# Kernel optimization log

Hardware: AMD Instinct MI355X
Metric: run time of the kernel (lower is better)

The kernel has to match this reference:

```python
"""Hybrid bidirectional encoder trunk: 2 layers of parallel head groups
(short gated convolution mixer + bidirectional multi-scale retention in chunkwise
recurrent form) sharing one combined input projection and one output projection,
followed by a gated ConvFFN channel mixer; pre-RMSNorm, plain residuals, final RMSNorm.

Inputs:  x (BATCH, SEQ, D_MODEL) float32, positions (BATCH, SEQ) int32, parameters.
Output:  (BATCH, SEQ, D_MODEL).
"""
import jax, jax.numpy as jnp
from jax import lax
import numpy as np

D_MODEL = 4096
BATCH = 4
SEQ = 4096
DEPTH = 2

MIX_WIDTH = D_MODEL
CONV_WIDTH = MIX_WIDTH // 2
CONV_GROUPS = 16
RET_WIDTH = MIX_WIDTH - CONV_WIDTH
RET_HEADS = 8
RET_HEAD_DIM = RET_WIDTH // RET_HEADS
CHUNK = 128
SHORT_CONV = 3
D_FF = 256 * ((8 * D_MODEL // 3 + 255) // 256)
ROPE_BASE = 10000.0
EPS = 1e-6
IN_COLS = 3 * CONV_WIDTH + 4 * RET_WIDTH


def rmsnorm(x, g):
    xf = x.astype(jnp.float32)
    y = xf * lax.rsqrt(jnp.mean(xf * xf, axis=-1, keepdims=True) + EPS)
    return (y * g.astype(jnp.float32)).astype(x.dtype)


def dwconv3(x, w, b):
    xp = jnp.pad(x, ((0, 0), (1, 1), (0, 0)))
    return xp[:, :-2] * w[0] + xp[:, 1:-1] * w[1] + xp[:, 2:] * w[2] + b


def rotary(t, cos, sin):
    t1, t2 = jnp.split(t, 2, axis=-1)
    return jnp.concatenate([t1 * cos - t2 * sin, t2 * cos + t1 * sin], axis=-1)


def bidir_retention(q, k, v, log_gamma):
    """Chunkwise-recurrent bidirectional retention.
    o_n = sum_{m<=n} gf^(n-m) q_n.k_m v_m + sum_{m>n} gb^(m-n) q_n.k_m v_m
    q,k,v (B,S,H,D); log_gamma (2,H) float32 (forward, backward). Returns (B,S,H,D)."""
    b, s, h, d = q.shape
    n = s // CHUNK

    def chunks(t):
        return t.reshape(b, n, CHUNK, h, d).transpose(0, 3, 1, 2, 4)

    q, k, v = chunks(q), chunks(k), chunks(v)
    lf = log_gamma[0][:, None]
    lb = log_gamma[1][:, None]
    pos = jnp.arange(CHUNK, dtype=jnp.float32)
    rel = pos[:, None] - pos[None, :]
    dec = jnp.where(rel >= 0,
                    jnp.exp(lf[:, :, None] * jnp.maximum(rel, 0.0)),
                    jnp.exp(lb[:, :, None] * jnp.maximum(-rel, 0.0)))
    scores = jnp.einsum('bhnid,bhnjd->bhnij', q, k) * dec[None, :, None]
    o = jnp.einsum('bhnij,bhnje->bhnie', scores, v)
    wk_f = jnp.exp(lf * (CHUNK - 1 - pos))
    wk_b = jnp.exp(lb * pos)
    kv_f = jnp.einsum('bhncd,bhnce->bhnde', k * wk_f[None, :, None, :, None], v)
    kv_b = jnp.einsum('bhncd,bhnce->bhnde', k * wk_b[None, :, None, :, None], v)
    g_chunk_f = jnp.exp(lf * CHUNK)[None, :, :, None]
    g_chunk_b = jnp.exp(lb * CHUNK)[None, :, :, None]

    def step_f(state, kv):
        return state * g_chunk_f + kv, state

    def step_b(state, kv):
        return state * g_chunk_b + kv, state

    zeros = jnp.zeros(kv_f.shape[:2] + kv_f.shape[3:], kv_f.dtype)
    _, state_f = lax.scan(step_f, zeros, jnp.moveaxis(kv_f, 2, 0))
    _, state_b = lax.scan(step_b, zeros, jnp.moveaxis(kv_b, 2, 0), reverse=True)
    state_f = jnp.moveaxis(state_f, 0, 2)
    state_b = jnp.moveaxis(state_b, 0, 2)
    wq_f = jnp.exp(lf * (pos + 1.0))[None, :, None, :, None]
    wq_b = jnp.exp(lb * (CHUNK - pos))[None, :, None, :, None]
    o = o + wq_f * jnp.einsum('bhnid,bhnde->bhnie', q, state_f) \
          + wq_b * jnp.einsum('bhnid,bhnde->bhnie', q, state_b)
    return o.transpose(0, 2, 3, 1, 4).reshape(b, s, h, d)


def setup_inputs(seed: int = 0) -> dict:
    key = jax.random.key(seed)
    ks = jax.random.split(key, 18)
    f32 = jnp.float32
    nrm = lambda k, shape, scale: jax.random.normal(k, shape, f32) * scale
    base_logit = jnp.asarray(np.log(2.0 ** (5 + np.arange(RET_HEADS)) - 1.0), f32)
    return {
        "x": nrm(ks[0], (BATCH, SEQ, D_MODEL), 1.0),
        "positions": jnp.broadcast_to(jnp.arange(SEQ, dtype=jnp.int32), (BATCH, SEQ)),
        "norm1_g": 1.0 + nrm(ks[1], (DEPTH, D_MODEL), 0.02),
        "w_in": nrm(ks[2], (DEPTH, D_MODEL, IN_COLS), D_MODEL ** -0.5),
        "conv_a_w": nrm(ks[3], (DEPTH, SHORT_CONV, CONV_WIDTH), SHORT_CONV ** -0.5),
        "conv_a_b": nrm(ks[4], (DEPTH, CONV_WIDTH), 0.02),
        "beta_a": 1.0 + nrm(ks[5], (DEPTH, CONV_WIDTH), 0.02),
        "ret_decay_logit": base_logit + nrm(ks[6], (DEPTH, 2, RET_HEADS), 0.05),
        "ret_gn_g": 1.0 + nrm(ks[7], (DEPTH, RET_WIDTH), 0.02),
        "w_out": nrm(ks[8], (DEPTH, MIX_WIDTH, D_MODEL), MIX_WIDTH ** -0.5),
        "norm2_g": 1.0 + nrm(ks[9], (DEPTH, D_MODEL), 0.02),
        "w_gate": nrm(ks[10], (DEPTH, D_MODEL, D_FF), D_MODEL ** -0.5),
        "w_up": nrm(ks[11], (DEPTH, D_MODEL, D_FF), D_MODEL ** -0.5),
        "ffn_conv_w": nrm(ks[12], (DEPTH, SHORT_CONV, D_FF), SHORT_CONV ** -0.5),
        "ffn_conv_b": nrm(ks[13], (DEPTH, D_FF), 0.02),
        "w_down": nrm(ks[14], (DEPTH, D_FF, D_MODEL), D_FF ** -0.5),
        "norm_f_g": 1.0 + nrm(ks[15], (D_MODEL,), 0.02),
    }


def reference(x, positions, norm1_g, w_in, conv_a_w, conv_a_b, beta_a, ret_decay_logit,
              ret_gn_g, w_out, norm2_g, w_gate, w_up, ffn_conv_w, ffn_conv_b, w_down,
              norm_f_g):
    b, s, _ = x.shape
    half = RET_HEAD_DIM // 2
    inv_freq = ROPE_BASE ** (-jnp.arange(half, dtype=jnp.float32) / half)
    ang = positions.astype(jnp.float32)[..., None] * inv_freq
    cos = jnp.cos(ang)[:, :, None, :].astype(x.dtype)
    sin = jnp.sin(ang)[:, :, None, :].astype(x.dtype)
    split_pts = [CONV_WIDTH, 2 * CONV_WIDTH, 3 * CONV_WIDTH,
                 3 * CONV_WIDTH + RET_WIDTH, 3 * CONV_WIDTH + 2 * RET_WIDTH,
                 3 * CONV_WIDTH + 3 * RET_WIDTH]

    for l in range(DEPTH):
        h = rmsnorm(x, norm1_g[l])
        proj = h @ w_in[l]
        a_b, a_c, a_x, r_q, r_k, r_v, r_g = jnp.split(proj, split_pts, axis=-1)
        ya = a_b * dwconv3(a_c * a_x, conv_a_w[l], conv_a_b[l])
        ya = rmsnorm(ya.reshape(b, s, CONV_GROUPS, CONV_WIDTH // CONV_GROUPS),
                     jnp.ones((), jnp.float32)).reshape(b, s, CONV_WIDTH) * beta_a[l]
        q = rotary(r_q.reshape(b, s, RET_HEADS, RET_HEAD_DIM), cos, sin) * (RET_HEAD_DIM ** -0.5)
        k = rotary(r_k.reshape(b, s, RET_HEADS, RET_HEAD_DIM), cos, sin)
        v = r_v.reshape(b, s, RET_HEADS, RET_HEAD_DIM)
        log_gamma = jax.nn.log_sigmoid(ret_decay_logit[l].astype(jnp.float32))
        o = bidir_retention(q, k, v, log_gamma).astype(jnp.float32)
        mu = jnp.mean(o, axis=-1, keepdims=True)
        var = jnp.mean(jnp.square(o - mu), axis=-1, keepdims=True)
        o = ((o - mu) * lax.rsqrt(var + EPS)).reshape(b, s, RET_WIDTH) * ret_gn_g[l]
        yr = o.astype(x.dtype) * jax.nn.silu(r_g)
        y = jnp.concatenate([ya.astype(x.dtype), yr], axis=-1) @ w_out[l]
        x = x + y
        h = rmsnorm(x, norm2_g[l])
        gate = dwconv3(h @ w_gate[l], ffn_conv_w[l], ffn_conv_b[l])
        x = x + (jax.nn.silu(gate) * (h @ w_up[l])) @ w_down[l]

    return rmsnorm(x, norm_f_g)
```

## Files before the change

### kernel.hip

```cpp
#include <hip/hip_runtime.h>
#include <cstdio>
#include <cstdint>

#ifndef PH_MASK
#define PH_MASK 0x3ff
#endif
#define PHON(k) ((PH_MASK >> (k)) & 1)
#ifndef PH_REPEAT
#define PH_REPEAT 0
#endif
#define PHREP(k) (((PH_REPEAT >> (k)) & 1) ? 2 : 1)
#ifndef MK_SPLIT
#define MK_SPLIT 0
#endif

namespace pg8 {
#define PG8_LAS __attribute__((address_space(3)))
typedef unsigned short bf16_t;
typedef short bf16x8 __attribute__((ext_vector_type(8)));
typedef float f32x4 __attribute__((ext_vector_type(4)));
typedef unsigned u32x4 __attribute__((ext_vector_type(4)));
constexpr int BM = 256, BK = 64, HALF = 128, HTB = HALF * BK * 2  , STAGE_BYTES = 8 * HTB, NXCD = 8, WGM = 8;

__host__ __device__ __forceinline__ int lds_byte(int r, int c) { const int st = (r >> 4) * 2 + (c >> 5), rr = r & 15, cc = c & 31, ob = rr * 64 + cc * 2; return st * 1024 + (ob ^ (((ob >> 9) & 1) << 5)); }
__host__ __device__ __forceinline__ void stage_rc(int b, int& R, int& C) { const int st = b / 1024, sb = b % 1024, swz = sb ^ (((sb >> 9) & 1) << 5); R = (st >> 1) * 16 + swz / 64; C = (st & 1) * 32 + (swz % 64) / 2; }
__host__ __device__ __forceinline__ int perm32(int rho) { const int n = rho >> 4, i = rho & 15; return 8 * (i >> 2) + 4 * n + (i & 3); }

struct Unit { int pm, pn; };
struct Gemm { const bf16_t* A; const bf16_t* Bt; int M, N, K; };

struct StaticOrder {
    int nM, nN, nwg, G, c;
    __host__ __device__ void init(int M, int N, int G_, int c_) { nM = M / BM; nN = N / BM; nwg = nM * nN; G = G_; c = c_; }
    __host__ __device__ bool next(int i, Unit& u) const {
        const long L = (long)i * G + c; if (L >= nwg) return false;
        int wgid = (int)L; { const int q = nwg / NXCD, r = nwg % NXCD, xcd = wgid % NXCD, off = wgid / NXCD; wgid = (xcd < r ? xcd * (q + 1) : r * (q + 1) + (xcd - r) * q) + off; }
        const int nig = WGM * nN, gid = wgid / nig, fm = gid * WGM, gsz = (nM - fm) < WGM ? (nM - fm) : WGM;
        u.pm = fm + ((wgid % nig) % gsz); u.pn = (wgid % nig) / gsz; return true;
    }
    __device__ __forceinline__ void a_ready(const Unit&) const {}
    __device__ __forceinline__ void done(const Unit&) const {}
};

#ifndef PROBE_GEMM
#define PROBE_GEMM 0
#endif
struct ProbeOrder : StaticOrder {
    __host__ __device__ bool next(int i, Unit& u) const { const bool ok = StaticOrder::next(i, u); if (PROBE_GEMM == 2) { u.pm = 0; u.pn = 0; } return ok; }
};
__device__ __forceinline__ unsigned cvt_pk_bf16(float lo, float hi) { unsigned r; asm volatile("v_cvt_pk_bf16_f32 %0, %1, %2" : "=v"(r) : "v"(lo), "v"(hi)); return r; }
__device__ __forceinline__ u32x4 pack8(const f32x4 a, const f32x4 b) { u32x4 w; w.x = cvt_pk_bf16(a[0], a[1]); w.y = cvt_pk_bf16(a[2], a[3]); w.z = cvt_pk_bf16(b[0], b[1]); w.w = cvt_pk_bf16(b[2], b[3]); return w; }

struct EpiIn {
    static constexpr bool PERM = true, AFTER_DRAIN = false;
    bf16_t* O; int ldc; const float* rstd; const float* cosb; const float* sinb;
    __device__ __forceinline__ void operator()(const f32x4 (&acc)[2][2][4][2], const Unit& u, int wr, int wc, int fr, int fq) const {
        asm volatile("" : "+v"(fr), "+v"(fq));
        const int row0 = u.pm * BM + wr * 64 + fr, col0 = u.pn * BM + wc * 32 + 8 * fq, typ = u.pn >> 3;
        const bool rot = (typ == 3) || (typ == 5); const float osc = (typ == 3) ? 0.0625f : 1.0f;
#pragma unroll
        for (int ai = 0; ai < 2; ++ai)
#pragma unroll
            for (int m = 0; m < 4; ++m) { const int row = row0 + ai * HALF + m * 16; const float rs = rstd[row]; bf16_t* rowp = O + (size_t)row * ldc + col0;
                if (rot) { const float sc = rs * osc; const float* cp = cosb + (size_t)row * 128 + wc * 32 + 8 * fq; const float* sp = sinb + (size_t)row * 128 + wc * 32 + 8 * fq;
                    const f32x4 c0 = *(const f32x4*)cp, c1 = *(const f32x4*)(cp + 4), s0 = *(const f32x4*)sp, s1 = *(const f32x4*)(sp + 4);
                    const f32x4 a0 = acc[ai][0][m][0] * sc, a1 = acc[ai][0][m][1] * sc, b0 = acc[ai][1][m][0] * sc, b1 = acc[ai][1][m][1] * sc;
                    *(u32x4*)(rowp) = pack8(a0 * c0 - b0 * s0, a1 * c1 - b1 * s1);
                    *(u32x4*)(rowp + HALF) = pack8(b0 * c0 + a0 * s0, b1 * c1 + a1 * s1);
                } else {
#pragma unroll
                    for (int bj = 0; bj < 2; ++bj) *(u32x4*)(rowp + bj * HALF) = pack8(acc[ai][bj][m][0] * rs, acc[ai][bj][m][1] * rs);
                } }
    }
};
struct EpiKV {
    static constexpr bool PERM = true, AFTER_DRAIN = false;
    bf16_t* KFT; bf16_t* KBT; bf16_t* VT; int ldc; const float* rstd; const float* cosT; const float* sinT; const float* lgam;
    __device__ __forceinline__ void operator()(const f32x4 (&acc)[2][2][4][2], const Unit& u, int wr, int wc, int fr, int fq) const {
        asm volatile("" : "+v"(fr), "+v"(fq));
        const int tok0 = u.pn * BM + wc * 32 + 8 * fq;
        if (u.pm < 8) {
            const int h = u.pm; const float lf = lgam[h], lb = lgam[8 + h];
#pragma unroll
            for (int bj = 0; bj < 2; ++bj) { const int tok = tok0 + bj * HALF; const f32x4 r0 = *(const f32x4*)(rstd + tok), r1 = *(const f32x4*)(rstd + tok + 4);
                f32x4 wf0, wf1, wb0, wb1; const int cpos = wc * 32 + 8 * fq;
#pragma unroll
                for (int j = 0; j < 4; ++j) { wf0[j] = __expf(lf * (float)(127 - (cpos + j))); wf1[j] = __expf(lf * (float)(127 - (cpos + 4 + j))); wb0[j] = __expf(lb * (float)(cpos + j)); wb1[j] = __expf(lb * (float)(cpos + 4 + j)); }
#pragma unroll
                for (int m = 0; m < 4; ++m) { const int d = wr * 64 + m * 16 + fr;
                    const float* cp = cosT + (size_t)d * ldc + tok; const float* sp = sinT + (size_t)d * ldc + tok;
                    const f32x4 c0 = *(const f32x4*)cp, c1 = *(const f32x4*)(cp + 4), s0 = *(const f32x4*)sp, s1 = *(const f32x4*)(sp + 4);
                    const f32x4 a0 = acc[0][bj][m][0] * r0, a1 = acc[0][bj][m][1] * r1, b0 = acc[1][bj][m][0] * r0, b1 = acc[1][bj][m][1] * r1;
                    const f32x4 o10 = a0 * c0 - b0 * s0, o11 = a1 * c1 - b1 * s1, o20 = b0 * c0 + a0 * s0, o21 = b1 * c1 + a1 * s1;
                    const size_t off1 = ((size_t)((tok >> 12) * 8 + h) * 32 + ((tok >> 7) & 31)) * 32768 + (size_t)d * 128 + (tok & 127), off2 = off1 + (size_t)128 * 128;
                    *(u32x4*)(KFT + off1) = pack8(o10 * wf0, o11 * wf1); *(u32x4*)(KFT + off2) = pack8(o20 * wf0, o21 * wf1);
                    *(u32x4*)(KBT + off1) = pack8(o10 * wb0, o11 * wb1); *(u32x4*)(KBT + off2) = pack8(o20 * wb0, o21 * wb1); } }
        } else {
#pragma unroll
            for (int bj = 0; bj < 2; ++bj) { const int tok = tok0 + bj * HALF; const f32x4 r0 = *(const f32x4*)(rstd + tok), r1 = *(const f32x4*)(rstd + tok + 4);
#pragma unroll
                for (int ai = 0; ai < 2; ++ai)
#pragma unroll
                    for (int m = 0; m < 4; ++m) *(u32x4*)(VT + ((size_t)((tok >> 12) * 8 + (u.pm - 8)) * 32 + ((tok >> 7) & 31)) * 32768 + (size_t)(wr * 64 + fr + ai * HALF + m * 16) * 128 + (tok & 127)) = pack8(acc[ai][bj][m][0] * r0, acc[ai][bj][m][1] * r1); }
        }
    }
};
struct EpiScale {
    static constexpr bool PERM = true, AFTER_DRAIN = false;
    bf16_t* O; int ldc; const float* rstd;
    __device__ __forceinline__ void operator()(const f32x4 (&acc)[2][2][4][2], const Unit& u, int wr, int wc, int fr, int fq) const {
        asm volatile("" : "+v"(fr), "+v"(fq));
        const int row0 = u.pm * BM + wr * 64 + fr, col0 = u.pn * BM + wc * 32 + 8 * fq;
#pragma unroll
        for (int ai = 0; ai < 2; ++ai)
#pragma unroll
            for (int m = 0; m < 4; ++m) { const int row = row0 + ai * HALF + m * 16; const float rs = rstd[row]; bf16_t* rowp = O + (size_t)row * ldc + col0;
#pragma unroll
                for (int bj = 0; bj < 2; ++bj) *(u32x4*)(rowp + bj * HALF) = pack8(acc[ai][bj][m][0] * rs, acc[ai][bj][m][1] * rs); }
    }
};
struct EpiRes {
    static constexpr bool PERM = true, AFTER_DRAIN = false;
    const float* xin32; bf16_t* xb; float* part; int ldc;
    __device__ __forceinline__ void operator()(const f32x4 (&acc)[2][2][4][2], const Unit& u, int wr, int wc, int fr, int fq) const {
        asm volatile("" : "+v"(fr), "+v"(fq));
        const int row0 = u.pm * BM + wr * 64 + fr, col0 = u.pn * BM + wc * 32 + 8 * fq;
#pragma unroll
        for (int ai = 0; ai < 2; ++ai)
#pragma unroll
            for (int m = 0; m < 4; ++m) { const int row = row0 + ai * HALF + m * 16; const size_t off = (size_t)row * ldc + col0; float ss = 0.f;
#pragma unroll
                for (int bj = 0; bj < 2; ++bj) { f32x4 x0, x1;
                    if (xin32) { x0 = *(const f32x4*)(xin32 + off + bj * HALF); x1 = *(const f32x4*)(xin32 + off + bj * HALF + 4); }
                    else { const u32x4 w = *(const u32x4*)(xb + off + bj * HALF);
                        x0 = (f32x4){__uint_as_float(w.x << 16), __uint_as_float(w.x & 0xffff0000u), __uint_as_float(w.y << 16), __uint_as_float(w.y & 0xffff0000u)};
                        x1 = (f32x4){__uint_as_float(w.z << 16), __uint_as_float(w.z & 0xffff0000u), __uint_as_float(w.w << 16), __uint_as_float(w.w & 0xffff0000u)}; }
                    const f32x4 v0 = x0 + acc[ai][bj][m][0], v1 = x1 + acc[ai][bj][m][1];
                    *(u32x4*)(xb + off + bj * HALF) = pack8(v0, v1);
                    ss += (v0[0] * v0[0] + v0[1] * v0[1]) + (v0[2] * v0[2] + v0[3] * v0[3]) + (v1[0] * v1[0] + v1[1] * v1[1]) + (v1[2] * v1[2] + v1[3] * v1[3]); }
                ss += __shfl_xor(ss, 16); ss += __shfl_xor(ss, 32);
                if (fq == 0) part[(size_t)row * 64 + u.pn * 4 + wc] = ss; }
    }
};

template <class Epi, class Sched, bool ALIGN_EPI = false, bool SP2 = false>
__device__ __forceinline__ void gemm_phase(PG8_LAS unsigned char* lds, const Gemm g, const Sched& S, const Epi& E) {
    int tid_ = threadIdx.x; asm volatile("" : "+v"(tid_));
    const int tid = tid_, wid = __builtin_amdgcn_readfirstlane(tid >> 6), lane = tid & 63, wr = wid >> 2, wc = wid & 3, fr = lane & 15, fq = lane >> 4;
    const int K = g.K, nt = K / BK;
    unsigned voffA[2], voffB[2];
#pragma unroll
    for (int i = 0; i < 2; ++i) { int R, C; stage_rc(tid * 16 + i * 8192, R, C); const int Rb = Epi::PERM ? ((R & ~31) + perm32(R & 31)) : R;
        voffA[i] = (unsigned)(R * K + C) * 2u; voffB[i] = (unsigned)(Rb * K + C) * 2u; }
    const size_t kstep = (size_t)(BK * 2);
    const size_t hstep = (size_t)HALF * K * 2;
    const size_t tstep = 2 * hstep;
    const unsigned ldsw = (unsigned)wid * 1024u;
    const int aoff = lds_byte(wr * 64 + fr, fq * 8), boff = lds_byte(wc * 32 + fr, fq * 8);
#define PG8_SA(b, h) (((b) * 2 + (h)) * HTB)
#define PG8_SB(b, h) ((4 + (b) * 2 + (h)) * HTB)
#define PG8_STAGE(bufoff, gbase, voff) do { _Pragma("unroll") for (int _i = 0; _i < 2; ++_i) \
        __builtin_amdgcn_global_load_lds((const unsigned*)((const char*)(gbase) + (voff)[_i]), (PG8_LAS unsigned*)(lds + (bufoff) + ldsw + _i * 8192), 16, 0, 0); } while (0)
#define PG8_LDA(dst, b, h) do { _Pragma("unroll") for (int m = 0; m < 4; ++m) _Pragma("unroll") for (int k = 0; k < 2; ++k) dst[m][k] = *(const PG8_LAS bf16x8*)(lds + PG8_SA(b, h) + aoff + m * 2048 + k * 1024); } while (0)
#define PG8_LDB(dst, b, h) do { _Pragma("unroll") for (int n = 0; n < 2; ++n) _Pragma("unroll") for (int k = 0; k < 2; ++k) dst[n][k] = *(const PG8_LAS bf16x8*)(lds + PG8_SB(b, h) + boff + n * 2048 + k * 1024); } while (0)
#define PG8_MMA(ai, bj, At, Bt) do { __builtin_amdgcn_s_setprio(1); _Pragma("unroll") for (int m = 0; m < 4; ++m) _Pragma("unroll") for (int n = 0; n < 2; ++n) _Pragma("unroll") for (int k = 0; k < 2; ++k) \
        acc[ai][bj][m][n] = __builtin_amdgcn_mfma_f32_16x16x32_bf16(Bt[n][k], At[m][k], acc[ai][bj][m][n], 0, 0, 0); __builtin_amdgcn_s_setprio(0); } while (0)
#define PG8_WAIT_V(n) asm volatile("s_waitcnt vmcnt(" #n ")" ::: "memory")
#define PG8_WAIT_L(n) asm volatile("s_waitcnt lgkmcnt(" #n ")" ::: "memory")
#define PG8_BAR __builtin_amdgcn_s_barrier()
#define PG8_SCHED __builtin_amdgcn_sched_barrier(0)
    Unit cur, nxt; int ui = 0;
    if (!S.next(0, cur)) return;
    f32x4 acc[2][2][4][2];
#pragma unroll
    for (int a = 0; a < 2; ++a)
#pragma unroll
        for (int b = 0; b < 2; ++b)
#pragma unroll
            for (int m = 0; m < 4; ++m)
#pragma unroll
                for (int n = 0; n < 2; ++n) acc[a][b][m][n] = (f32x4){0.f, 0.f, 0.f, 0.f};
    bf16x8 At[4][2], B0[2][2], B1[2][2];
    const char* cA = (const char*)g.A + (size_t)cur.pm * tstep; const char* cB = (const char*)g.Bt + (size_t)cur.pn * tstep;
    S.a_ready(cur);
    if constexpr (SP2) {
        PG8_STAGE(PG8_SB(0, 0), cB, voffB); PG8_STAGE(PG8_SB(0, 1), cB + hstep, voffB); PG8_STAGE(PG8_SA(0, 0), cA, voffA); PG8_STAGE(PG8_SA(0, 1), cA + hstep, voffA);
// ... 274 lines not shown
}
__device__ __forceinline__ void cvt_matrix(Frame& F, const float* W, int K, int N, const float* gain, bf16* WT, int dst_row0, bool in_perm, int& it, int it_end_prev, LAS float* scr) {
    const int nnb = N / 64, nitems = (K / 64) * nnb, NGW = F.G * NWAVES;
    for (; it < it_end_prev + nitems; it += NGW) {
        const int r = it - it_end_prev, kb = r / nnb, nb = r % nnb; const int n0s = nb * 64; int n0d = dst_row0 + n0s;
        if (in_perm) { const int blk = n0s >> 11, dblk = (blk < 4) ? blk : (blk == 4 ? 5 : (blk == 5 ? 6 : 4)); n0d = dblk * 2048 + (n0s & 2047); }
        cvt_item(W, N, gain, WT, K, kb * 64, n0s, n0d, scr, F.lane);
    }
}

__device__ __forceinline__ void rstd_from_part(Frame& F, float* rstd) {
    const int gw = F.vcu * NWAVES + F.wave, NGW = F.G * NWAVES;
    for (int row = gw; row < M; row += NGW) { const float s = wave_sum(F_part[(size_t)row * 64 + F.lane]); if (F.lane == 0) rstd[row] = 1.0f / sqrtf(s * (1.0f / D) + EPS); }
}
__device__ __forceinline__ void p0_phase(Frame& F, int l) {
    LAS float* scr = (LAS float*)(F.lds + RING_OFF + F.wave * 16640);
    const int gw = F.vcu * NWAVES + F.wave, NGW = F.G * NWAVES;
    int it = gw, base = 0;
    cvt_matrix(F, F_w_in + (size_t)l * D * IN_COLS, D, IN_COLS, F_norm1_g + l * D, F_WIN, 0, true, it, base, scr); base += (D / 64) * (IN_COLS / 64);
    cvt_matrix(F, F_w_out + (size_t)l * D * D, D, D, nullptr, F_WOUT, 0, false, it, base, scr); base += (D / 64) * (D / 64);
    cvt_matrix(F, F_w_gate + (size_t)l * D * FF, D, FF, F_norm2_g + l * D, F_WGU, 0, false, it, base, scr); base += (D / 64) * (FF / 64);
    cvt_matrix(F, F_w_up + (size_t)l * D * FF, D, FF, F_norm2_g + l * D, F_WGU, FF, false, it, base, scr); base += (D / 64) * (FF / 64);
    cvt_matrix(F, F_w_down + (size_t)l * FF * D, FF, D, nullptr, F_WDN, 0, false, it, base, scr);
    if (l == 0) {
        for (int m = gw; m < M; m += NGW) { const float* xr = F_x + (size_t)m * D + 8 * F.lane; f32x4 v[16]; float ss = 0.f;
#pragma unroll
            for (int j = 0; j < 8; ++j) { v[2 * j] = *(const f32x4*)(xr + 512 * j); v[2 * j + 1] = *(const f32x4*)(xr + 512 * j + 4); }
#pragma unroll
            for (int j = 0; j < 16; ++j) ss += (v[j].x * v[j].x + v[j].y * v[j].y) + (v[j].z * v[j].z + v[j].w * v[j].w);
            ss = wave_sum(ss); if (F.lane == 0) F_rstd1[m] = 1.0f / sqrtf(ss * (1.0f / D) + EPS);
            bf16* o = F_XB + (size_t)m * D + 8 * F.lane;
#pragma unroll
            for (int j = 0; j < 8; ++j) *(v4u*)(o + 512 * j) = pg8::pack8(v[2 * j], v[2 * j + 1]); }
        { const int gt = gw * 64 + F.lane, NT = NGW * 64; const int j = gt & 127;
          const float inv = exp2f(-(float)j * (13.287712379549449f / 128.0f));
          for (int idx = gt; idx < M * 128; idx += NT) { const int m = idx >> 7; const float ang = (float)F_pos[m] * inv;
              const double a = (double)ang, k = rint(a * 0.15915494309189535), r = a - k * 6.283185307179586; const float rf = (float)r;
              const float c = cosf(rf), s = sinf(rf);
              F_cosb[idx] = c; F_sinb[idx] = s; F_cosT[(size_t)j * M + m] = c; F_sinT[(size_t)j * M + m] = s; } }
        if (blockIdx.x == 0 && F.tid < DEPTH * 2 * RH) { const float xl = F_dlogit[F.tid]; const float t = __expf(-xl);
            const float ser = t * (1.0f - t * (0.5f - t * (0.33333334f - t * (0.25f - t * 0.2f)))); F_lgam[F.tid] = -((t < 0.04f) ? ser : __logf(1.0f + t)); }
    } else rstd_from_part(F, F_rstd1);
}

__device__ __forceinline__ void mixer_a(Frame& F, int l) {
    const int gw = F.vcu * NWAVES + F.wave, NGW = F.G * NWAVES;
    for (int item = gw; item < (M / 32) * 4; item += NGW) {
        const int t0 = (item >> 2) * 32, c0 = (item & 3) * 512 + F.lane * 8;
        float w0[8], w1[8], w2[8], bb[8], be[8];
        { const float* cw = F_conv_a_w + (size_t)l * 3 * CW + c0; const float* cb = F_conv_a_b + (size_t)l * CW + c0; const float* bt = F_beta_a + (size_t)l * CW + c0;
#pragma unroll
          for (int j = 0; j < 8; ++j) { w0[j] = cw[j]; w1[j] = cw[CW + j]; w2[j] = cw[2 * CW + j]; bb[j] = cb[j]; be[j] = bt[j]; } }
        float pp[8], pc[8], pn[8];
        auto prod = [&](int t, float (&p)[8]) { const bf16* r = F_PROJ + (size_t)t * N1 + c0; float a[8], b[8]; unpack8(*(const v4u*)(r + COL_AC), a); unpack8(*(const v4u*)(r + COL_AX), b);
#pragma unroll
            for (int j = 0; j < 8; ++j) p[j] = a[j] * b[j]; };
        if ((t0 & (SEQ - 1)) == 0) {
#pragma unroll
            for (int j = 0; j < 8; ++j) pp[j] = 0.f;
        } else prod(t0 - 1, pp);
        prod(t0, pc);
        for (int t = t0; t < t0 + 32; ++t) {
            if ((t & (SEQ - 1)) == SEQ - 1) {
#pragma unroll
                for (int j = 0; j < 8; ++j) pn[j] = 0.f;
            } else prod(t + 1, pn);
            float ab[8], y[8]; unpack8(*(const v4u*)(F_PROJ + (size_t)t * N1 + COL_AB + c0), ab); float ss = 0.f;
#pragma unroll
            for (int j = 0; j < 8; ++j) { y[j] = ab[j] * (w0[j] * pp[j] + w1[j] * pc[j] + w2[j] * pn[j] + bb[j]); ss += y[j] * y[j]; }
            ss += __shfl_xor(ss, 1); ss += __shfl_xor(ss, 2); ss += __shfl_xor(ss, 4); ss += __shfl_xor(ss, 8);
            const float r = 1.0f / sqrtf(ss * (1.0f / 128.0f) + EPS);
            v4u o; o.x = pk2(y[0] * r * be[0], y[1] * r * be[1]); o.y = pk2(y[2] * r * be[2], y[3] * r * be[3]); o.z = pk2(y[4] * r * be[4], y[5] * r * be[5]); o.w = pk2(y[6] * r * be[6], y[7] * r * be[7]);
            *(v4u*)(F_YCAT + (size_t)t * D + c0) = o;
#pragma unroll
            for (int j = 0; j < 8; ++j) { pp[j] = pc[j]; pc[j] = pn[j]; }
        }
    }
}

#define MFMA32(a, b, c) __builtin_amdgcn_mfma_f32_32x32x16_bf16((a), (b), (c), 0, 0, 0)
struct ScanFrags { bf16x8 a[4], b0[4], b1[4]; };
__device__ __forceinline__ void scan_load(ScanFrags& f, const bf16* kt, const bf16* vt, const int half) {
#pragma unroll
    for (int k = 0; k < 4; ++k) { const int ks = 4 * half + k; f.a[k] = *(const bf16x8*)(kt + 16 * ks); f.b0[k] = *(const bf16x8*)(vt + 16 * ks); f.b1[k] = *(const bf16x8*)(vt + 32 * CHUNK + 16 * ks); }
}
__device__ __forceinline__ void scan_phase(Frame& F, int l) {
    const int gw = F.vcu * NWAVES + F.wave, NGW = F.G * NWAVES, li = F.lane & 31, hh = F.lane >> 5;
    for (int unit = gw; unit < BATCH * RH * 2 * 8 * 4; unit += NGW) {
        const int eq = unit & 3, dblk = (unit >> 2) & 7, dir = (unit >> 5) & 1, h = (unit >> 6) & 7, b = unit >> 9;
        const size_t blk0 = (size_t)(b * RH + h) * NCH * (HD * CHUNK);
        const bf16* KT = (dir ? F_KBT : F_KFT) + blk0 + (size_t)(dblk * 32 + li) * CHUNK + 8 * hh;
        const bf16* VT = F_VT + blk0 + (size_t)(eq * 64 + li) * CHUNK + 8 * hh;
        bf16* ST = (dir ? F_SBT : F_SFT) + ((size_t)(b * RH + h) * NCH * HD + eq * 64 + li) * HD + dblk * 32 + 4 * hh;
        const float g128 = __expf(128.0f * F_lgam[l * 16 + dir * 8 + h]);
        f32x16 s0, s1;
#pragma unroll
        for (int r = 0; r < 16; ++r) { s0[r] = 0.f; s1[r] = 0.f; }
        ScanFrags fa, fb;
        { const int n0 = dir ? (NCH - 1) : 0; scan_load(fa, KT + (size_t)n0 * HD * CHUNK, VT + (size_t)n0 * HD * CHUNK, 0); }
        for (int step = 0; step < NCH; ++step) {
            const int n = dir ? (NCH - 1 - step) : step, nn = dir ? (n - 1) : (n + 1);
            const bf16* kt = KT + (size_t)n * HD * CHUNK; const bf16* vt = VT + (size_t)n * HD * CHUNK;
            scan_load(fb, kt, vt, 1);
            bf16* st = ST + (size_t)n * HD * HD;
#pragma unroll
            for (int g = 0; g < 4; ++g) { v2u a; a.x = pk2(s0[4 * g], s0[4 * g + 1]); a.y = pk2(s0[4 * g + 2], s0[4 * g + 3]); *(v2u*)(st + 8 * g) = a;
                v2u c; c.x = pk2(s1[4 * g], s1[4 * g + 1]); c.y = pk2(s1[4 * g + 2], s1[4 * g + 3]); *(v2u*)(st + 32 * HD + 8 * g) = c; }
#pragma unroll
            for (int r = 0; r < 16; ++r) { s0[r] *= g128; s1[r] *= g128; }
#pragma unroll
            for (int k = 0; k < 4; ++k) { s0 = MFMA32(fa.a[k], fa.b0[k], s0); s1 = MFMA32(fa.a[k], fa.b1[k], s1); }
            if (step + 1 < NCH) scan_load(fa, KT + (size_t)nn * HD * CHUNK, VT + (size_t)nn * HD * CHUNK, 0);
#pragma unroll
            for (int k = 0; k < 4; ++k) { s0 = MFMA32(fb.a[k], fb.b0[k], s0); s1 = MFMA32(fb.a[k], fb.b1[k], s1); }
        }
    }
}

__device__ __forceinline__ void dma16(const char* g, LAS unsigned char* l) { __builtin_amdgcn_global_load_lds((const unsigned*)g, (LAS unsigned*)l, 16, 0, 0); }
__device__ __forceinline__ void intra_dma(Frame& F, const int kind, const int p, LAS unsigned char* dst, int b, int h, int n, int w, int lane) {
    const int tok0 = b * SEQ + n * CHUNK;
    if (kind == 4) {
        const int r0 = w * 4 + (lane >> 4), c = (lane & 15) ^ (r0 & 15);
        const char* g0 = (const char*)F_VT + (((size_t)(b * RH + h) * NCH + n) * (HD * CHUNK)) * 2 + c * 16;
#pragma unroll
        for (int q = 0; q < 4; ++q) { const int row = q * 32 + r0, e = 128 * (row >> 6) + 64 * p + (row & 63); dma16(g0 + (size_t)e * CHUNK * 2, dst + q * 8192 + w * 1024); }
    } else {
        const int r0 = w * 2 + (lane >> 5), c = (lane & 31) ^ (r0 & 15);
        if (kind == 0 || kind == 1) {
            const char* g0 = (const char*)F_PROJ + ((size_t)(tok0 + (kind == 1 ? 64 * p : 0) + r0) * N1 + (kind == 0 ? COL_Q : COL_K) + h * HD) * 2 + c * 16;
#pragma unroll
            for (int q = 0; q < (kind == 0 ? 8 : 4); ++q) dma16(g0 + (size_t)q * 16 * N1 * 2, dst + q * 8192 + w * 1024);
        } else {
            const char* g0 = (const char*)(kind == 2 ? F_SFT : F_SBT) + ((size_t)(b * RH + h) * NCH + n) * HD * HD * 2 + c * 16;
#pragma unroll
            for (int q = 0; q < 4; ++q) { const int row = q * 16 + r0, e = 128 * (row >> 5) + 32 * p + (row & 31); dma16(g0 + (size_t)e * HD * 2, dst + q * 8192 + w * 1024); }
        }
    }
}
__device__ __forceinline__ void intra_phase(Frame& F, int l) {
    LAS unsigned char* QS = F.lds + RING_OFF; LAS unsigned char* BUF = QS + 65536; LAS float* red1 = (LAS float*)(QS + 131072); LAS float* red2 = red1 + 256;
    const int w = F.wave, ib = w & 3, eh = w >> 2, li = F.lane & 31, hh = F.lane >> 5, sw = li & 15, yx = hh ^ sw;
    const float L2E = 1.4426950408889634f;
    const int nun = BATCH * RH * NCH;
    if (F.vcu < nun) { const int u0 = F.vcu; intra_dma(F, 0, 0, QS, u0 >> 8, (u0 >> 5) & 7, u0 & 31, w, F.lane); intra_dma(F, 1, 0, BUF, u0 >> 8, (u0 >> 5) & 7, u0 & 31, w, F.lane); }
    for (int unit = F.vcu; unit < nun; unit += F.G) {
        const int n = unit & 31, h = (unit >> 5) & 7, b = unit >> 8;
        const int nxt = unit + F.G; const bool has_next = nxt < nun; const int n2 = nxt & 31, h2 = (nxt >> 5) & 7, b2 = nxt >> 8;
        int i = 32 * ib + li; asm volatile("" : "+v"(i));
        const int tok0 = b * SEQ + n * CHUNK, tok = tok0 + i;
        const float lf = F_lgam[l * 16 + h], lb = F_lgam[l * 16 + 8 + h];
        const float lf2 = lf * L2E, lb2 = lb * L2E;
        const LAS unsigned char* qrow = QS + (32 * ib + li) * 512;
#define QF(s) (*(const LAS bf16x8*)(qrow + (((2 * (s)) ^ yx) << 4)))
        bf16x8 pf[4][2];
        f32x16 acc[4];
#pragma unroll
        for (int et = 0; et < 4; ++et)
#pragma unroll
            for (int r = 0; r < 16; ++r) acc[et][r] = 0.f;
#pragma unroll
        for (int t = 0; t < 12; ++t) {
            VM_WAIT(); __syncthreads();
            LAS unsigned char* nb = BUF + ((t + 1) & 1) * 32768; const LAS unsigned char* cb = BUF + (t & 1) * 32768;
            int ln = F.lane; asm volatile("" : "+v"(ln));
            if (t < 11) { const int t1 = t + 1; intra_dma(F, t1 < 2 ? 1 : (t1 < 6 ? 2 : (t1 < 10 ? 3 : 4)), t1 < 2 ? t1 : (t1 < 6 ? t1 - 2 : (t1 < 10 ? t1 - 6 : t1 - 10)), nb, b, h, n, w, ln); }
            else if (has_next) intra_dma(F, 1, 0, nb, b2, h2, n2, w, ln);
            if (t == 10 && has_next) intra_dma(F, 0, 0, QS, b2, h2, n2, w, ln);
            if (t < 2) {
#pragma unroll
                for (int jtl = 0; jtl < 2; ++jtl) { const int jt = 2 * t + jtl; const LAS unsigned char* krow = cb + (32 * jtl + li) * 512;
                    f32x16 sc;
#pragma unroll
                    for (int r = 0; r < 16; ++r) sc[r] = 0.f;
#pragma unroll
                    for (int s = 0; s < 16; ++s) { const bf16x8 a = *(const LAS bf16x8*)(krow + (((2 * s) ^ yx) << 4)); sc = MFMA32(a, QF(s), sc); }
#pragma unroll
                    for (int s2 = 0; s2 < 2; ++s2) {
                        float pv[8];
#pragma unroll
                        for (int jj = 0; jj < 8; ++jj) { const int r = 8 * s2 + jj; const int j = 32 * jt + (r & 3) + 8 * (r >> 2) + 4 * hh; const int dd = i - j;
                            const float e = (dd >= 0) ? lf2 * (float)dd : lb2 * (float)(-dd); pv[jj] = sc[r] * exp2f(e); }
                        v4u pw; pw.x = pk2(pv[0], pv[1]); pw.y = pk2(pv[2], pv[3]); pw.z = pk2(pv[4], pv[5]); pw.w = pk2(pv[6], pv[7]);
                        pf[jt][s2] = __builtin_bit_cast(bf16x8, pw); } }
            } else if (t < 10) {
                const int et = (t - 2) & 3; const LAS unsigned char* srow = cb + (32 * eh + li) * 512;
#pragma unroll
                for (int s = 0; s < 16; ++s) { const bf16x8 a = *(const LAS bf16x8*)(srow + (((2 * s) ^ yx) << 4)); acc[et] = MFMA32(a, QF(s), acc[et]); }
                if (t == 5) { const float ratio = __expf(lf * (float)(i + 1) - lb * (float)(CHUNK - i));
#pragma unroll
                    for (int e2 = 0; e2 < 4; ++e2)
#pragma unroll
                        for (int r = 0; r < 16; ++r) acc[e2][r] *= ratio; }
                if (t == 9) { const float wb = __expf(lb * (float)(CHUNK - i));
#pragma unroll
                    for (int e2 = 0; e2 < 4; ++e2)
#pragma unroll
                        for (int r = 0; r < 16; ++r) acc[e2][r] *= wb; }
            } else {
                const int p = t - 10;
#pragma unroll
                for (int etl = 0; etl < 2; ++etl) { const int et = 2 * p + etl; const LAS unsigned char* vrow = cb + (64 * eh + 32 * etl + li) * 256 + 8 * hh;
#pragma unroll
                    for (int jt = 0; jt < 4; ++jt)
#pragma unroll
                        for (int s2 = 0; s2 < 2; ++s2) { const v2u lo = *(const LAS v2u*)(vrow + (((4 * jt + 2 * s2) ^ sw) << 4)), hi = *(const LAS v2u*)(vrow + (((4 * jt + 2 * s2 + 1) ^ sw) << 4));
                            v4u aw; aw.x = lo.x; aw.y = lo.y; aw.z = hi.x; aw.w = hi.y;
                            acc[et] = MFMA32(__builtin_bit_cast(bf16x8, aw), pf[jt][s2], acc[et]); } }
            }
        }
#undef QF
        float s = 0.f;
#pragma unroll
        for (int et = 0; et < 4; ++et)
#pragma unroll
            for (int r = 0; r < 16; ++r) s += acc[et][r];
        s += __shfl_xor(s, 32);
        if (hh == 0) red1[w * 32 + li] = s;
        LDS_WAIT(); __syncthreads();
        const float mean = (red1[ib * 32 + li] + red1[(ib + 4) * 32 + li]) * (1.0f / HD);
        float q = 0.f;
#pragma unroll
        for (int et = 0; et < 4; ++et)
#pragma unroll
            for (int r = 0; r < 16; ++r) { const float dlt = acc[et][r] - mean; q += dlt * dlt; }
        q += __shfl_xor(q, 32);
        if (hh == 0) red2[w * 32 + li] = q;
        LDS_WAIT(); __syncthreads();
        const float rstd = 1.0f / sqrtf((red2[ib * 32 + li] + red2[(ib + 4) * 32 + li]) * (1.0f / HD) + EPS);
        { const float* gn = F_gn_g + (size_t)l * RW + h * HD; const bf16* gp = F_PROJ + (size_t)tok * N1 + COL_G + h * HD; bf16* yp = F_YCAT + (size_t)tok * D + CW + h * HD;
#pragma unroll
          for (int et = 0; et < 4; ++et)
#pragma unroll
              for (int g = 0; g < 4; ++g) { const int e4 = 128 * eh + 32 * et + 8 * g + 4 * hh; const f32x4 gv = *(const f32x4*)(gn + e4); const v2u gw2 = *(const v2u*)(gp + e4);
                  const float gt[4] = {bflo(gw2.x), bfhi(gw2.x), bflo(gw2.y), bfhi(gw2.y)}; float y[4];
#pragma unroll
                  for (int j = 0; j < 4; ++j) { const float sg = gt[j] / (1.0f + __expf(-gt[j])); y[j] = (acc[et][4 * g + j] - mean) * rstd * gv[j] * sg; }
                  v2u o; o.x = pk2(y[0], y[1]); o.y = pk2(y[2], y[3]); *(v2u*)(yp + e4) = o; } }
    }
    VM_WAIT(); __syncthreads();
}

__device__ __forceinline__ void act_phase(Frame& F, int l) {
    const int gw = F.vcu * NWAVES + F.wave, NGW = F.G * NWAVES;
    for (int item = gw; item < (M / 32) * 22; item += NGW) {
        const int tb = item / 22, cg = item - tb * 22; const int t0 = tb * 32, c0 = cg * 512 + F.lane * 8;
        if (c0 >= FF) continue;
        float w0[8], w1[8], w2[8], bb[8];
        { const float* cw = F_ffn_w + (size_t)l * 3 * FF + c0; const float* cb = F_ffn_b + (size_t)l * FF + c0;
#pragma unroll
          for (int j = 0; j < 8; ++j) { w0[j] = cw[j]; w1[j] = cw[FF + j]; w2[j] = cw[2 * FF + j]; bb[j] = cb[j]; } }
        float gp[8], gc[8], gn[8];
        if ((t0 & (SEQ - 1)) == 0) {
#pragma unroll
            for (int j = 0; j < 8; ++j) gp[j] = 0.f;
        } else unpack8(*(const v4u*)(F_GU + (size_t)(t0 - 1) * NGU + c0), gp);
        unpack8(*(const v4u*)(F_GU + (size_t)t0 * NGU + c0), gc);
        for (int t = t0; t < t0 + 32; ++t) {
            if ((t & (SEQ - 1)) == SEQ - 1) {
#pragma unroll
                for (int j = 0; j < 8; ++j) gn[j] = 0.f;
            } else unpack8(*(const v4u*)(F_GU + (size_t)(t + 1) * NGU + c0), gn);
            float u[8], y[8]; unpack8(*(const v4u*)(F_GU + (size_t)t * NGU + FF + c0), u);
#pragma unroll
            for (int j = 0; j < 8; ++j) { const float z = w0[j] * gp[j] + w1[j] * gc[j] + w2[j] * gn[j] + bb[j]; y[j] = z / (1.0f + __expf(-z)) * u[j]; }
            v4u o; o.x = pk2(y[0], y[1]); o.y = pk2(y[2], y[3]); o.z = pk2(y[4], y[5]); o.w = pk2(y[6], y[7]);
            *(v4u*)(F_ACT + (size_t)t * FF + c0) = o;
#pragma unroll
            for (int j = 0; j < 8; ++j) { gp[j] = gc[j]; gc[j] = gn[j]; }
        }
    }
}

__device__ __forceinline__ void final_phase(Frame& F) {
    const int gw = F.vcu * NWAVES + F.wave, NGW = F.G * NWAVES;
    for (int m = gw; m < M; m += NGW) {
        const float s = wave_sum(F_part[(size_t)m * 64 + F.lane]); const float rs = 1.0f / sqrtf(s * (1.0f / D) + EPS);
        const bf16* xr = F_XB + (size_t)m * D + 8 * F.lane; float* orow = F_out + (size_t)m * D + 8 * F.lane; const float* gr = F_norm_f + 8 * F.lane;
#pragma unroll
        for (int j = 0; j < 8; ++j) { float v[8]; unpack8(*(const v4u*)(xr + 512 * j), v); const f32x4 g0 = *(const f32x4*)(gr + 512 * j), g1 = *(const f32x4*)(gr + 512 * j + 4);
            *(f32x4*)(orow + 512 * j) = (f32x4){v[0] * rs * g0[0], v[1] * rs * g0[1], v[2] * rs * g0[2], v[3] * rs * g0[3]};
            *(f32x4*)(orow + 512 * j + 4) = (f32x4){v[4] * rs * g1[0], v[5] * rs * g1[1], v[6] * rs * g1[2], v[7] * rs * g1[3]}; }
    }
}

constexpr int PH_PER_LAYER = 9, N_PHASES = DEPTH * PH_PER_LAYER + 1;

__global__ void __launch_bounds__(NWAVES * 64, 2) enc_fwd(Args args) {
    extern __shared__ __attribute__((aligned(16))) unsigned char lds[];
    Frame F;
    F.lds = (LAS unsigned char*)lds;
// ... 74 lines not shown
```

Baseline: 13.37 ms.

## Store K/V/state tensors in MFMA-fragment-ordered layout for contiguous loads

Changes the global layout of the transposed K (forward/backward weighted), V, and chunk state buffers so that each lane's MFMA operand fragment is stored contiguously. The producing epilogues and scan write in this fragment order, and the scan loads plus intra-chunk LDS DMA/reads become plain lane-linear 16-byte accesses without XOR swizzles or two-half gathers. The intent is to cut address arithmetic and LDS/global access inefficiency in the retention phases. In exchange, the epilogue stores shrink from 16-byte to 8-byte writes, which may lower global write efficiency.

```diff
diff --git a/kernel.hip b/kernel.hip
--- a/kernel.hip
+++ b/kernel.hip
@@ -49,6 +49,8 @@
     __host__ __device__ bool next(int i, Unit& u) const { const bool ok = StaticOrder::next(i, u); if (PROBE_GEMM == 2) { u.pm = 0; u.pn = 0; } return ok; }
 };
 __device__ __forceinline__ unsigned cvt_pk_bf16(float lo, float hi) { unsigned r; asm volatile("v_cvt_pk_bf16_f32 %0, %1, %2" : "=v"(r) : "v"(lo), "v"(hi)); return r; }
+typedef unsigned u32x2 __attribute__((ext_vector_type(2)));
+__device__ __forceinline__ u32x2 pack4(const f32x4 a) { u32x2 w; w.x = cvt_pk_bf16(a[0], a[1]); w.y = cvt_pk_bf16(a[2], a[3]); return w; }
 __device__ __forceinline__ u32x4 pack8(const f32x4 a, const f32x4 b) { u32x4 w; w.x = cvt_pk_bf16(a[0], a[1]); w.y = cvt_pk_bf16(a[2], a[3]); w.z = cvt_pk_bf16(b[0], b[1]); w.w = cvt_pk_bf16(b[2], b[3]); return w; }
 
 struct EpiIn {
@@ -65,8 +67,10 @@
                 if (rot) { const float sc = rs * osc; const float* cp = cosb + (size_t)row * 128 + wc * 32 + 8 * fq; const float* sp = sinb + (size_t)row * 128 + wc * 32 + 8 * fq;
                     const f32x4 c0 = *(const f32x4*)cp, c1 = *(const f32x4*)(cp + 4), s0 = *(const f32x4*)sp, s1 = *(const f32x4*)(sp + 4);
                     const f32x4 a0 = acc[ai][0][m][0] * sc, a1 = acc[ai][0][m][1] * sc, b0 = acc[ai][1][m][0] * sc, b1 = acc[ai][1][m][1] * sc;
-                    *(u32x4*)(rowp) = pack8(a0 * c0 - b0 * s0, a1 * c1 - b1 * s1);
-                    *(u32x4*)(rowp + HALF) = pack8(b0 * c0 + a0 * s0, b1 * c1 + a1 * s1);
+                    bf16_t* rp2 = O + (size_t)row * ldc + u.pn * BM + 16 * (2 * wc + (fq >> 1)) + 4 * (fq & 1);
+                    const f32x4 o10 = a0 * c0 - b0 * s0, o11 = a1 * c1 - b1 * s1, o20 = b0 * c0 + a0 * s0, o21 = b1 * c1 + a1 * s1;
+                    *(u32x2*)(rp2) = pack4(o10); *(u32x2*)(rp2 + 8) = pack4(o11);
+                    *(u32x2*)(rp2 + HALF) = pack4(o20); *(u32x2*)(rp2 + HALF + 8) = pack4(o21);
                 } else {
 #pragma unroll
                     for (int bj = 0; bj < 2; ++bj) *(u32x4*)(rowp + bj * HALF) = pack8(acc[ai][bj][m][0] * rs, acc[ai][bj][m][1] * rs);
@@ -78,7 +82,7 @@
     bf16_t* KFT; bf16_t* KBT; bf16_t* VT; int ldc; const float* rstd; const float* cosT; const float* sinT; const float* lgam;
     __device__ __forceinline__ void operator()(const f32x4 (&acc)[2][2][4][2], const Unit& u, int wr, int wc, int fr, int fq) const {
         asm volatile("" : "+v"(fr), "+v"(fq));
-        const int tok0 = u.pn * BM + wc * 32 + 8 * fq;
+        const int tok0 = u.pn * BM + wc * 32 + 8 * fq, ks = 2 * wc + (fq >> 1), jh = fq & 1;
         if (u.pm < 8) {
             const int h = u.pm; const float lf = lgam[h], lb = lgam[8 + h];
 #pragma unroll
@@ -86,22 +90,25 @@
                 f32x4 wf0, wf1, wb0, wb1; const int cpos = wc * 32 + 8 * fq;
 #pragma unroll
                 for (int j = 0; j < 4; ++j) { wf0[j] = __expf(lf * (float)(127 - (cpos + j))); wf1[j] = __expf(lf * (float)(127 - (cpos + 4 + j))); wb0[j] = __expf(lb * (float)(cpos + j)); wb1[j] = __expf(lb * (float)(cpos + 4 + j)); }
+                const size_t blk = ((size_t)((tok >> 12) * 8 + h) * 32 + ((tok >> 7) & 31)) * 32768;
 #pragma unroll
                 for (int m = 0; m < 4; ++m) { const int d = wr * 64 + m * 16 + fr;
                     const float* cp = cosT + (size_t)d * ldc + tok; const float* sp = sinT + (size_t)d * ldc + tok;
                     const f32x4 c0 = *(const f32x4*)cp, c1 = *(const f32x4*)(cp + 4), s0 = *(const f32x4*)sp, s1 = *(const f32x4*)(sp + 4);
                     const f32x4 a0 = acc[0][bj][m][0] * r0, a1 = acc[0][bj][m][1] * r1, b0 = acc[1][bj][m][0] * r0, b1 = acc[1][bj][m][1] * r1;
                     const f32x4 o10 = a0 * c0 - b0 * s0, o11 = a1 * c1 - b1 * s1, o20 = b0 * c0 + a0 * s0, o21 = b1 * c1 + a1 * s1;
-                    const size_t off1 = ((size_t)((tok >> 12) * 8 + h) * 32 + ((tok >> 7) & 31)) * 32768 + (size_t)d * 128 + (tok & 127), off2 = off1 + (size_t)128 * 128;
-                    *(u32x4*)(KFT + off1) = pack8(o10 * wf0, o11 * wf1); *(u32x4*)(KFT + off2) = pack8(o20 * wf0, o21 * wf1);
-                    *(u32x4*)(KBT + off1) = pack8(o10 * wb0, o11 * wb1); *(u32x4*)(KBT + off2) = pack8(o20 * wb0, o21 * wb1); } }
+                    const size_t e0 = blk + (size_t)((((d >> 5) * 8 + ks) * 64 + (d & 31)) * 8 + 4 * jh), e1 = e0 + 32 * 8;
+                    *(u32x2*)(KFT + e0) = pack4(o10 * wf0); *(u32x2*)(KFT + e1) = pack4(o11 * wf1); *(u32x2*)(KFT + e0 + 4 * 4096) = pack4(o20 * wf0); *(u32x2*)(KFT + e1 + 4 * 4096) = pack4(o21 * wf1);
+                    *(u32x2*)(KBT + e0) = pack4(o10 * wb0); *(u32x2*)(KBT + e1) = pack4(o11 * wb1); *(u32x2*)(KBT + e0 + 4 * 4096) = pack4(o20 * wb0); *(u32x2*)(KBT + e1 + 4 * 4096) = pack4(o21 * wb1); } }
         } else {
 #pragma unroll
             for (int bj = 0; bj < 2; ++bj) { const int tok = tok0 + bj * HALF; const f32x4 r0 = *(const f32x4*)(rstd + tok), r1 = *(const f32x4*)(rstd + tok + 4);
+                const size_t blk = ((size_t)((tok >> 12) * 8 + (u.pm - 8)) * 32 + ((tok >> 7) & 31)) * 32768;
 #pragma unroll
                 for (int ai = 0; ai < 2; ++ai)
 #pragma unroll
-                    for (int m = 0; m < 4; ++m) *(u32x4*)(VT + ((size_t)((tok >> 12) * 8 + (u.pm - 8)) * 32 + ((tok >> 7) & 31)) * 32768 + (size_t)(wr * 64 + fr + ai * HALF + m * 16) * 128 + (tok & 127)) = pack8(acc[ai][bj][m][0] * r0, acc[ai][bj][m][1] * r1); }
+                    for (int m = 0; m < 4; ++m) { const int f = wr * 64 + fr + ai * HALF + m * 16; const size_t e0 = blk + (size_t)((((f >> 5) * 8 + ks) * 64 + (f & 31)) * 8 + 4 * jh);
+                        *(u32x2*)(VT + e0) = pack4(acc[ai][bj][m][0] * r0); *(u32x2*)(VT + e0 + 32 * 8) = pack4(acc[ai][bj][m][1] * r1); } }
         }
     }
 };
@@ -542,16 +549,16 @@
 struct ScanFrags { bf16x8 a[4], b0[4], b1[4]; };
 __device__ __forceinline__ void scan_load(ScanFrags& f, const bf16* kt, const bf16* vt, const int half) {
 #pragma unroll
-    for (int k = 0; k < 4; ++k) { const int ks = 4 * half + k; f.a[k] = *(const bf16x8*)(kt + 16 * ks); f.b0[k] = *(const bf16x8*)(vt + 16 * ks); f.b1[k] = *(const bf16x8*)(vt + 32 * CHUNK + 16 * ks); }
+    for (int k = 0; k < 4; ++k) { const int ks = 4 * half + k; f.a[k] = *(const bf16x8*)(kt + 512 * ks); f.b0[k] = *(const bf16x8*)(vt + 512 * ks); f.b1[k] = *(const bf16x8*)(vt + 8 * 512 + 512 * ks); }
 }
 __device__ __forceinline__ void scan_phase(Frame& F, int l) {
-    const int gw = F.vcu * NWAVES + F.wave, NGW = F.G * NWAVES, li = F.lane & 31, hh = F.lane >> 5;
+    const int gw = F.vcu * NWAVES + F.wave, NGW = F.G * NWAVES;
     for (int unit = gw; unit < BATCH * RH * 2 * 8 * 4; unit += NGW) {
         const int eq = unit & 3, dblk = (unit >> 2) & 7, dir = (unit >> 5) & 1, h = (unit >> 6) & 7, b = unit >> 9;
         const size_t blk0 = (size_t)(b * RH + h) * NCH * (HD * CHUNK);
-        const bf16* KT = (dir ? F_KBT : F_KFT) + blk0 + (size_t)(dblk * 32 + li) * CHUNK + 8 * hh;
-        const bf16* VT = F_VT + blk0 + (size_t)(eq * 64 + li) * CHUNK + 8 * hh;
-        bf16* ST = (dir ? F_SBT : F_SFT) + ((size_t)(b * RH + h) * NCH * HD + eq * 64 + li) * HD + dblk * 32 + 4 * hh;
+        const bf16* KT = (dir ? F_KBT : F_KFT) + blk0 + (size_t)(dblk * 8 * 64 + F.lane) * 8;
+        const bf16* VT = F_VT + blk0 + (size_t)(2 * eq * 8 * 64 + F.lane) * 8;
+        bf16* ST = (dir ? F_SBT : F_SFT) + (size_t)(b * RH + h) * NCH * (HD * HD) + (size_t)(((2 * eq) * 16 + 2 * dblk) * 64 + F.lane) * 8;
         const float g128 = __expf(128.0f * F_lgam[l * 16 + dir * 8 + h]);
         f32x16 s0, s1;
 #pragma unroll
@@ -564,8 +571,11 @@
             scan_load(fb, kt, vt, 1);
             bf16* st = ST + (size_t)n * HD * HD;
 #pragma unroll
-            for (int g = 0; g < 4; ++g) { v2u a; a.x = pk2(s0[4 * g], s0[4 * g + 1]); a.y = pk2(s0[4 * g + 2], s0[4 * g + 3]); *(v2u*)(st + 8 * g) = a;
-                v2u c; c.x = pk2(s1[4 * g], s1[4 * g + 1]); c.y = pk2(s1[4 * g + 2], s1[4 * g + 3]); *(v2u*)(st + 32 * HD + 8 * g) = c; }
+            for (int sp = 0; sp < 2; ++sp) {
+                v4u a; a.x = pk2(s0[8 * sp], s0[8 * sp + 1]); a.y = pk2(s0[8 * sp + 2], s0[8 * sp + 3]); a.z = pk2(s0[8 * sp + 4], s0[8 * sp + 5]); a.w = pk2(s0[8 * sp + 6], s0[8 * sp + 7]);
+                *(v4u*)(st + sp * 512) = a;
+                v4u c; c.x = pk2(s1[8 * sp], s1[8 * sp + 1]); c.y = pk2(s1[8 * sp + 2], s1[8 * sp + 3]); c.z = pk2(s1[8 * sp + 4], s1[8 * sp + 5]); c.w = pk2(s1[8 * sp + 6], s1[8 * sp + 7]);
+                *(v4u*)(st + 16 * 512 + sp * 512) = c; }
 #pragma unroll
             for (int r = 0; r < 16; ++r) { s0[r] *= g128; s1[r] *= g128; }
 #pragma unroll
@@ -581,21 +591,18 @@
 __device__ __forceinline__ void intra_dma(Frame& F, const int kind, const int p, LAS unsigned char* dst, int b, int h, int n, int w, int lane) {
     const int tok0 = b * SEQ + n * CHUNK;
     if (kind == 4) {
-        const int r0 = w * 4 + (lane >> 4), c = (lane & 15) ^ (r0 & 15);
-        const char* g0 = (const char*)F_VT + (((size_t)(b * RH + h) * NCH + n) * (HD * CHUNK)) * 2 + c * 16;
-#pragma unroll
-        for (int q = 0; q < 4; ++q) { const int row = q * 32 + r0, e = 128 * (row >> 6) + 64 * p + (row & 63); dma16(g0 + (size_t)e * CHUNK * 2, dst + q * 8192 + w * 1024); }
+        const char* g0 = (const char*)F_VT + (((size_t)(b * RH + h) * NCH + n) * (HD * CHUNK)) * 2 + (size_t)(w * 64 + lane) * 16;
+#pragma unroll
+        for (int q = 0; q < 4; ++q) dma16(g0 + (size_t)(4 * (q >> 1) + 2 * p + (q & 1)) * 8192, dst + q * 8192 + w * 1024);
+    } else if (kind == 2 || kind == 3) {
+        const char* g0 = (const char*)(kind == 2 ? F_SFT : F_SBT) + ((size_t)(b * RH + h) * NCH + n) * HD * HD * 2 + (size_t)lane * 16;
+#pragma unroll
+        for (int q = 0; q < 4; ++q) { const int idx = q * 8 + w, ehl = idx >> 4, sx = idx & 15; dma16(g0 + (size_t)(((4 * ehl + p) * 16 + sx) * 1024), dst + q * 8192 + w * 1024); }
     } else {
         const int r0 = w * 2 + (lane >> 5), c = (lane & 31) ^ (r0 & 15);
-        if (kind == 0 || kind == 1) {
-            const char* g0 = (const char*)F_PROJ + ((size_t)(tok0 + (kind == 1 ? 64 * p : 0) + r0) * N1 + (kind == 0 ? COL_Q : COL_K) + h * HD) * 2 + c * 16;
-#pragma unroll
-            for (int q = 0; q < (kind == 0 ? 8 : 4); ++q) dma16(g0 + (size_t)q * 16 * N1 * 2, dst + q * 8192 + w * 1024);
-        } else {
-            const char* g0 = (const char*)(kind == 2 ? F_SFT : F_SBT) + ((size_t)(b * RH + h) * NCH + n) * HD * HD * 2 + c * 16;
-#pragma unroll
-            for (int q = 0; q < 4; ++q) { const int row = q * 16 + r0, e = 128 * (row >> 5) + 32 * p + (row & 31); dma16(g0 + (size_t)e * HD * 2, dst + q * 8192 + w * 1024); }
-        }
+        const char* g0 = (const char*)F_PROJ + ((size_t)(tok0 + (kind == 1 ? 64 * p : 0) + r0) * N1 + (kind == 0 ? COL_Q : COL_K) + h * HD) * 2 + c * 16;
+#pragma unroll
+        for (int q = 0; q < (kind == 0 ? 8 : 4); ++q) dma16(g0 + (size_t)q * 16 * N1 * 2, dst + q * 8192 + w * 1024);
     }
 }
 __device__ __forceinline__ void intra_phase(Frame& F, int l) {
@@ -644,9 +651,9 @@
                         v4u pw; pw.x = pk2(pv[0], pv[1]); pw.y = pk2(pv[2], pv[3]); pw.z = pk2(pv[4], pv[5]); pw.w = pk2(pv[6], pv[7]);
                         pf[jt][s2] = __builtin_bit_cast(bf16x8, pw); } }
             } else if (t < 10) {
-                const int et = (t - 2) & 3; const LAS unsigned char* srow = cb + (32 * eh + li) * 512;
-#pragma unroll
-                for (int s = 0; s < 16; ++s) { const bf16x8 a = *(const LAS bf16x8*)(srow + (((2 * s) ^ yx) << 4)); acc[et] = MFMA32(a, QF(s), acc[et]); }
+                const int et = (t - 2) & 3; const LAS unsigned char* srow = cb + (eh * 16 * 64 + F.lane) * 16;
+#pragma unroll
+                for (int s = 0; s < 16; ++s) { const bf16x8 a = *(const LAS bf16x8*)(srow + s * 1024); acc[et] = MFMA32(a, QF(s), acc[et]); }
                 if (t == 5) { const float ratio = __expf(lf * (float)(i + 1) - lb * (float)(CHUNK - i));
 #pragma unroll
                     for (int e2 = 0; e2 < 4; ++e2)
@@ -660,13 +667,11 @@
             } else {
                 const int p = t - 10;
 #pragma unroll
-                for (int etl = 0; etl < 2; ++etl) { const int et = 2 * p + etl; const LAS unsigned char* vrow = cb + (64 * eh + 32 * etl + li) * 256 + 8 * hh;
+                for (int etl = 0; etl < 2; ++etl) { const int et = 2 * p + etl; const LAS unsigned char* vrow = cb + ((2 * eh + etl) * 8 * 64 + F.lane) * 16;
 #pragma unroll
                     for (int jt = 0; jt < 4; ++jt)
 #pragma unroll
-                        for (int s2 = 0; s2 < 2; ++s2) { const v2u lo = *(const LAS v2u*)(vrow + (((4 * jt + 2 * s2) ^ sw) << 4)), hi = *(const LAS v2u*)(vrow + (((4 * jt + 2 * s2 + 1) ^ sw) << 4));
-                            v4u aw; aw.x = lo.x; aw.y = lo.y; aw.z = hi.x; aw.w = hi.y;
-                            acc[et] = MFMA32(__builtin_bit_cast(bf16x8, aw), pf[jt][s2], acc[et]); } }
+                        for (int s2 = 0; s2 < 2; ++s2) { const bf16x8 a = *(const LAS bf16x8*)(vrow + (2 * jt + s2) * 1024); acc[et] = MFMA32(a, pf[jt][s2], acc[et]); } }
             }
         }
 #undef QF
```

Measured after the change: 13.14 ms. No clear change (-1.8%).
